# Kernel tuning notes

Measured on AMD Instinct MI355X. Metric: run time of the kernel, lower is better.

Reference implementation:

```python
"""One inference step of a hybrid diffusion / flow-matching backbone (context-as-prefix, adaLN).

Each of the DEPTH layers runs three token mixers in parallel on the same RMS-normalised,
adaLN-modulated input, all fed by ONE combined input projection:
  A) 2-D neighbourhood attention over the latent grid (8 heads x 64) with a learned per-head
     relative-position bias; latent queries additionally attend to ALL context keys in the same softmax.
  B) multi-scale pooling mixer (4 channel groups, centred mean windows 2/4/8/16, minus token).
  C) Conformer convolution module (GLU -> depthwise conv width 31 -> LayerNorm -> swish).
Each branch is projected to D_MODEL, merged with per-channel sigmoid gates (from the input), then one
output projection; gated residual; then a SwiGLU FFN sub-layer; one final RMSNorm.
Context tokens use c_ctx for modulation and only see context tokens; latent tokens use c.

Inputs:
  x_prompt (BATCH, SEQ, D_MODEL)        context tokens of new requests (group i)
  x_sample (DEC_BATCH, DEC_SEQ, D_MODEL) noisy latent tokens (group ii), grid width GRID_W
  cache_k, cache_v (DEC_BATCH, DEPTH, PAST_LEN, NA_HEADS, NA_HEAD_DIM) cached context keys / values
  c (DEC_BATCH, D_MODEL) conditioning vectors; c_ctx (D_MODEL,) learned context conditioning
  followed by the per-layer weights (stacked over DEPTH) and final_g.
Output tuple:
  (y_prompt (BATCH, SEQ, D_MODEL),
   y_sample (DEC_BATCH, DEC_SEQ, D_MODEL),
   new_k (BATCH, DEPTH, SEQ, NA_HEADS, NA_HEAD_DIM),
   new_v (BATCH, DEPTH, SEQ, NA_HEADS, NA_HEAD_DIM))
"""
import jax, jax.numpy as jnp
from jax import lax
import numpy as np

D_MODEL = 1024
BATCH = 16
SEQ = 256
DEPTH = 4
DEC_BATCH = 2
DEC_SEQ = 1024
PAST_LEN = 256

GRID_W = 64
NA_HEADS = 8
NA_HEAD_DIM = D_MODEL // 16
NA_WIDTH = NA_HEADS * NA_HEAD_DIM
NA_KH = 8
NA_KW = 16
POOL_WINDOWS = (2, 4, 8, 16)
POOL_GROUPS = 4
POOL_WIDTH = D_MODEL // 4
POOL_GROUP_DIM = POOL_WIDTH // POOL_GROUPS
CONV_WIDTH = D_MODEL // 4
CONV_K = 31
N_BRANCH = 3
N_IN = 3 * NA_WIDTH + POOL_WIDTH + 2 * CONV_WIDTH + N_BRANCH * D_MODEL
FFN_HIDDEN = ((8 * D_MODEL + 3 * 256 - 1) // (3 * 256)) * 256
N_MOD = 6
EPS = 1e-6
NEG_INF = -1e30


def _rmsnorm(x, g):
    xf = x.astype(jnp.float32)
    y = xf * lax.rsqrt(jnp.mean(xf * xf, axis=-1, keepdims=True) + EPS)
    return (y * g.astype(jnp.float32)).astype(x.dtype)


def _layernorm(x, g, b):
    xf = x.astype(jnp.float32)
    mu = jnp.mean(xf, axis=-1, keepdims=True)
    xc = xf - mu
    y = xc * lax.rsqrt(jnp.mean(xc * xc, axis=-1, keepdims=True) + EPS)
    return (y * g.astype(jnp.float32) + b.astype(jnp.float32)).astype(x.dtype)


def _modulation(cond, w_mod, b_mod):
    m = jax.nn.silu(cond) @ w_mod + b_mod
    return jnp.split(m[:, None, :], N_MOD, axis=-1)


def _split_in(u):
    B, L, _ = u.shape
    bounds = np.cumsum([NA_WIDTH, NA_WIDTH, NA_WIDTH, POOL_WIDTH, 2 * CONV_WIDTH]).tolist()
    q, k, v, p_in, c_in, g_in = jnp.split(u, bounds, axis=-1)
    shp = (B, L, NA_HEADS, NA_HEAD_DIM)
    return q.reshape(shp), k.reshape(shp), v.reshape(shp), p_in, c_in, g_in


def _context_attention(q, k, v):
    B, L, H, dh = q.shape
    s = jnp.einsum('bqhd,bkhd->bhqk', q, k).astype(jnp.float32) * (dh ** -0.5)
    p = jax.nn.softmax(s, axis=-1).astype(v.dtype)
    return jnp.einsum('bhqk,bkhd->bqhd', p, v).reshape(B, L, H * dh)


def _neighbourhood_attention(q, k, v, k_ctx, v_ctx, rpb):
    B, L, H, dh = q.shape
    rows = L // GRID_W
    kh = min(NA_KH, rows)
    r = jnp.arange(rows)
    row_start = jnp.clip(r - kh // 2, 0, rows - kh)
    row_idx = row_start[:, None] + jnp.arange(kh)[None, :]
    c = jnp.arange(GRID_W)
    col_start = jnp.clip(c - NA_KW // 2, 0, GRID_W - NA_KW)
    col_in = (c[None, :] >= col_start[:, None]) & (c[None, :] < col_start[:, None] + NA_KW)
    qg = q.reshape(B, rows, GRID_W, H, dh)
    kg = k.reshape(B, rows, GRID_W, H, dh)[:, row_idx]
    vg = v.reshape(B, rows, GRID_W, H, dh)[:, row_idx]
    scale = dh ** -0.5
    s_loc = jnp.einsum('brqhd,brjkhd->bhrqjk', qg, kg).astype(jnp.float32) * scale
    ri = (row_idx - r[:, None]) + NA_KH - 1
    ci = jnp.clip(c[None, :] - c[:, None], -(NA_KW - 1), NA_KW - 1) + NA_KW - 1
    bias = rpb[:, ri[:, None, :, None], ci[None, :, None, :]]
    s_loc = jnp.where(col_in[None, None, None, :, None, :],
                      s_loc + bias[None].astype(jnp.float32), NEG_INF)
    s_ctx = jnp.einsum('brqhd,bchd->bhrqc', qg, k_ctx).astype(jnp.float32) * scale
    n_loc = kh * GRID_W
    s = jnp.concatenate([s_loc.reshape(B, H, rows, GRID_W, n_loc), s_ctx], axis=-1)
    p = jax.nn.softmax(s, axis=-1)
    p_loc = p[..., :n_loc].reshape(B, H, rows, GRID_W, kh, GRID_W).astype(v.dtype)
    p_ctx = p[..., n_loc:].astype(v.dtype)
    o = (jnp.einsum('bhrqjk,brjkhd->brqhd', p_loc, vg)
         + jnp.einsum('bhrqc,bchd->brqhd', p_ctx, v_ctx))
    return o.reshape(B, L, H * dh)


def _pool_mixer(p_in, w_pool, pool_scale):
    B, L, C = p_in.shape
    pf = p_in.astype(jnp.float32)
    cs = jnp.concatenate([jnp.zeros((B, 1, C), jnp.float32), lax.cumsum(pf, axis=1)], axis=1)
    t = jnp.arange(L)
    outs = []
    for g, w in enumerate(POOL_WINDOWS):
        lo = jnp.clip(t - w // 2, 0, L)
        hi = jnp.clip(t - w // 2 + w, 0, L)
        seg = cs[:, :, g * POOL_GROUP_DIM:(g + 1) * POOL_GROUP_DIM]
        cnt = (hi - lo).astype(jnp.float32)[None, :, None]
        outs.append((seg[:, hi] - seg[:, lo]) / cnt)
    pooled = (jnp.concatenate(outs, axis=-1) - pf).astype(p_in.dtype)
    y = jnp.einsum('blgc,gcd->blgd', pooled.reshape(B, L, POOL_GROUPS, POOL_GROUP_DIM), w_pool)
    return y.reshape(B, L, POOL_WIDTH) * pool_scale


def _conv_mixer(c_in, w_dw, b_dw, conv_norm_g, conv_norm_b):
    a, g = jnp.split(c_in, 2, axis=-1)
    h = a * jax.nn.sigmoid(g)
    h = lax.conv_general_dilated(h, w_dw[:, None, :], window_strides=(1,),
                                 padding=[(CONV_K // 2, CONV_K // 2)],
                                 dimension_numbers=('NWC', 'WIO', 'NWC'),
                                 feature_group_count=CONV_WIDTH) + b_dw
    h = _layernorm(h, conv_norm_g, conv_norm_b)
    return jax.nn.silu(h)


def _layer(x, mod, k_ctx, v_ctx, norm1_g, norm2_g, w_in, b_gate, rpb, w_oa, w_pool, pool_scale,
           w_ob, w_dw, b_dw, conv_norm_g, conv_norm_b, w_oc, w_out, w_gu, w_down):
    shift1, scale1, gate1, shift2, scale2, gate2 = mod
    B, L, D = x.shape
    h = _rmsnorm(x, norm1_g) * (1 + scale1) + shift1
    u = h @ w_in
    q, k, v, p_in, c_in, g_in = _split_in(u)
    if k_ctx is None:
        y_a = _context_attention(q, k, v)
        kv_out = (k, v)
    else:
        y_a = _neighbourhood_attention(q, k, v, k_ctx, v_ctx, rpb)
        kv_out = None
    y_a = y_a @ w_oa
    y_b = _pool_mixer(p_in, w_pool, pool_scale) @ w_ob
    y_c = _conv_mixer(c_in, w_dw, b_dw, conv_norm_g, conv_norm_b) @ w_oc
    gates = jax.nn.sigmoid(g_in + b_gate).reshape(B, L, N_BRANCH, D)
    merged = gates[:, :, 0] * y_a + gates[:, :, 1] * y_b + gates[:, :, 2] * y_c
    x = x + gate1 * (merged @ w_out)
    h2 = _rmsnorm(x, norm2_g) * (1 + scale2) + shift2
    a, b = jnp.split(h2 @ w_gu, 2, axis=-1)
    x = x + gate2 * ((jax.nn.silu(a) * b) @ w_down)
    return x, kv_out


def setup_inputs(seed: int = 0) -> dict:
    key = jax.random.key(seed)
    ks = jax.random.split(key, 32)

    def nrm(k, shape, scale):
        return scale * jax.random.normal(k, shape, jnp.float32)

    D = D_MODEL
    kv_shape = (DEC_BATCH, DEPTH, PAST_LEN, NA_HEADS, NA_HEAD_DIM)
    return {
        "x_prompt": nrm(ks[0], (BATCH, SEQ, D), 1.0),
        "x_sample": nrm(ks[1], (DEC_BATCH, DEC_SEQ, D), 1.0),
        "cache_k": nrm(ks[2], kv_shape, 1.0),
        "cache_v": nrm(ks[3], kv_shape, 1.0),
        "c": nrm(ks[4], (DEC_BATCH, D), 1.0),
        "c_ctx": nrm(ks[5], (D,), 1.0),
        "w_mod": nrm(ks[6], (DEPTH, D, N_MOD * D), 0.5 * D ** -0.5),
        "b_mod": nrm(ks[7], (DEPTH, N_MOD * D), 0.02),
        "norm1_g": 1.0 + nrm(ks[8], (DEPTH, D), 0.05),
        "norm2_g": 1.0 + nrm(ks[9], (DEPTH, D), 0.05),
        "w_in": nrm(ks[10], (DEPTH, D, N_IN), D ** -0.5),
        "b_gate": nrm(ks[11], (DEPTH, N_BRANCH * D), 0.02),
        "rpb": nrm(ks[12], (DEPTH, NA_HEADS, 2 * NA_KH - 1, 2 * NA_KW - 1), 0.1),
        "w_oa": nrm(ks[13], (DEPTH, NA_WIDTH, D), NA_WIDTH ** -0.5),
        "w_pool": nrm(ks[14], (DEPTH, POOL_GROUPS, POOL_GROUP_DIM, POOL_GROUP_DIM), POOL_GROUP_DIM ** -0.5),
        "pool_scale": 1.0 + nrm(ks[15], (DEPTH, POOL_WIDTH), 0.05),
        "w_ob": nrm(ks[16], (DEPTH, POOL_WIDTH, D), POOL_WIDTH ** -0.5),
        "w_dw": nrm(ks[17], (DEPTH, CONV_K, CONV_WIDTH), CONV_K ** -0.5),
        "b_dw": nrm(ks[18], (DEPTH, CONV_WIDTH), 0.02),
        "conv_norm_g": 1.0 + nrm(ks[19], (DEPTH, CONV_WIDTH), 0.05),
        "conv_norm_b": nrm(ks[20], (DEPTH, CONV_WIDTH), 0.02),
        "w_oc": nrm(ks[21], (DEPTH, CONV_WIDTH, D), CONV_WIDTH ** -0.5),
        "w_out": nrm(ks[22], (DEPTH, D, D), D ** -0.5),
        "w_gu": nrm(ks[23], (DEPTH, D, 2 * FFN_HIDDEN), D ** -0.5),
        "w_down": nrm(ks[24], (DEPTH, FFN_HIDDEN, D), FFN_HIDDEN ** -0.5),
        "final_g": 1.0 + nrm(ks[25], (D,), 0.05),
    }


def reference(x_prompt, x_sample, cache_k, cache_v, c, c_ctx, w_mod, b_mod, norm1_g, norm2_g,
              w_in, b_gate, rpb, w_oa, w_pool, pool_scale, w_ob, w_dw, b_dw, conv_norm_g,
              conv_norm_b, w_oc, w_out, w_gu, w_down, final_g):
    xp = x_prompt
    xs = x_sample
    ks_out, vs_out = [], []
    for l in range(DEPTH):
        prm = dict(norm1_g=norm1_g[l], norm2_g=norm2_g[l], w_in=w_in[l], b_gate=b_gate[l],
                   rpb=rpb[l], w_oa=w_oa[l], w_pool=w_pool[l], pool_scale=pool_scale[l],
                   w_ob=w_ob[l], w_dw=w_dw[l], b_dw=b_dw[l], conv_norm_g=conv_norm_g[l],
                   conv_norm_b=conv_norm_b[l], w_oc=w_oc[l], w_out=w_out[l], w_gu=w_gu[l],
                   w_down=w_down[l])
        mod_ctx = _modulation(c_ctx[None, :], w_mod[l], b_mod[l])
        mod_lat = _modulation(c, w_mod[l], b_mod[l])
        xp, kv = _layer(xp, mod_ctx, None, None, **prm)
        xs, _ = _layer(xs, mod_lat, cache_k[:, l], cache_v[:, l], **prm)
        ks_out.append(kv[0])
        vs_out.append(kv[1])
    y_prompt = _rmsnorm(xp, final_g)
    y_sample = _rmsnorm(xs, final_g)
    new_k = jnp.stack(ks_out, axis=1)
    new_v = jnp.stack(vs_out, axis=1)
    return (y_prompt, y_sample, new_k, new_v)
```

## Files before the change

kernel.hip:

```cpp
#include <hip/hip_runtime.h>
#include <cstdio>
#include <cstdint>

#ifndef MK_PER_PHASE
#define MK_PER_PHASE 0
#endif

#ifndef MK_REPEAT
#define MK_REPEAT 0
#endif
#define MK_REPS(bit) ((MK_REPEAT >> (bit)) & 1 ? 2 : 1)
#ifndef MK_VAR
#define MK_VAR 0
#endif

constexpr int D = 1024, MP = 4096, MS = 2048, M = MP + MS, DEPTH = 4;
constexpr int NIN = 5376, FFN = 2816, NGU = 2 * FFN, NMOD = 6 * D;
constexpr int NAW = 512, PW = 256, CW = 256, CONVK = 31;
constexpr float EPS = 1e-6f;
constexpr float LOG2E = 1.4426950408889634f;
constexpr float QSCALE = 0.125f * LOG2E;

constexpr size_t MiB = 1u << 20;
constexpr size_t WS_CTL = 0, CTL_ZERO_BYTES = 5 * MiB / 4;
// ... 520 lines not shown
struct StageRegs { u32x4 kv[4], vv[4]; };
__device__ __forceinline__ void attn_stage_load(StageRegs& R, const bf16_t* ksrc, const bf16_t* vsrc, int vld, int nkeys, int tid) {
    const int nch = nkeys * 8, sh = nkeys == 256 ? 5 : 3;
#pragma unroll
    for (int i = 0; i < 4; ++i) { int q = tid + 512 * i; q = q < nch ? q : nch - 1;
        R.kv[i] = *(const u32x4*)(ksrc + (size_t)(q >> 3) * NAW + 8 * (q & 7));
        R.vv[i] = *(const u32x4*)(vsrc + (size_t)(q >> sh) * vld + 8 * (q & ((1 << sh) - 1))); }
}
__device__ __forceinline__ void attn_stage_store(const StageRegs& R, int nkeys, LAS unsigned char* kl, LAS unsigned char* vl, int tid) {
    const int nch = nkeys * 8, sh = nkeys == 256 ? 5 : 3;
#pragma unroll
    for (int i = 0; i < 4; ++i) { const int q = tid + 512 * i; if (q < nch) {
        const int key = q >> 3, c = q & 7, d = q >> sh, cv = q & ((1 << sh) - 1);
        *(LAS u32x4*)(kl + key * 128 + ((c ^ (key & 7)) << 4)) = R.kv[i];
        *(LAS u32x4*)(vl + d * 512 + ((cv ^ (d & 15)) << 4)) = R.vv[i]; } }
}
__device__ __forceinline__ void attn_lds_frag(KVFrag& f, const LAS unsigned char* kl, const LAS unsigned char* vl, int kt, int r32, int hf) {
    const int key = 32 * kt + r32;
#pragma unroll
    for (int s = 0; s < 4; ++s) f.k[s] = *(const LAS bf16x8*)(kl + key * 128 + (((2 * s + hf) ^ (key & 7)) << 4));
#pragma unroll
    for (int dt = 0; dt < 2; ++dt)
#pragma unroll
        for (int ks = 0; ks < 2; ++ks) { const int d = 32 * dt + r32; f.v[dt][ks] = *(const LAS bf16x8*)(vl + d * 512 + (((4 * kt + 2 * ks + hf) ^ (d & 15)) << 4)); }
}
__device__ __forceinline__ void attn_prompt_lds(const AttnPtrs& P, const LAS unsigned char* kl, const LAS unsigned char* vl, int bh, int qt, int lane) {
    const int r32 = lane & 31, hf = lane >> 5, b = bh >> 3, h = bh & 7;
    const int qrow = b * 256 + qt * 32 + r32;
    bf16x8 qf[4];
#pragma unroll
    for (int s = 0; s < 4; ++s) qf[s] = *(const bf16x8*)(P.Q + (size_t)qrow * NAW + h * 64 + 16 * s + 8 * hf);
    AttnState st; st.m = -1e30f; st.l = 0.f;
#pragma unroll
    for (int i = 0; i < 16; ++i) { st.o0[i] = 0.f; st.o1[i] = 0.f; }
    KVFrag fa, fb;
    attn_lds_frag(fa, kl, vl, 0, r32, hf);
#pragma unroll 1
    for (int t = 0; t < 8; t += 2) {
        attn_lds_frag(fb, kl, vl, t + 1, r32, hf);
        attn_tile(st, qf, fa, false, nullptr, 0, 0, 0);
        if (t + 2 < 8) attn_lds_frag(fa, kl, vl, t + 2, r32, hf);
        attn_tile(st, qf, fb, false, nullptr, 0, 0, 0);
    }
    attn_store(st, P.Abr + (size_t)qrow * D + h * 64, hf);
}
constexpr int ATT_PART_FLOATS = 34 * 64;
__device__ __forceinline__ void attn_sample_block(const AttnPtrs& P, LAS unsigned char* kl, LAS unsigned char* vl, const LAS float* rpl, LAS float* parts, int blk, int wave, int lane) {
    const int r32 = lane & 31, hf = lane >> 5, tid = wave * 64 + lane;
    const int bs = blk >> 6, h = (blk >> 3) & 7, i2 = (blk & 7) * 2;
    const int u = wave >> 1, half = wave & 1, r = i2 + (u >> 1), qh = u & 1;
    const int qrow = MP + bs * 1024 + r * 64 + qh * 32 + r32;
    const int cq = qh * 32 + r32; int cs = cq - 8; cs = cs < 0 ? 0 : (cs > 48 ? 48 : cs);
    int rs = r - 4; rs = rs < 0 ? 0 : (rs > 8 ? 8 : rs);
    int rs0 = i2 - 4; rs0 = rs0 < 0 ? 0 : (rs0 > 8 ? 8 : rs0);
    int rs1 = i2 - 3; rs1 = rs1 < 0 ? 0 : (rs1 > 8 ? 8 : rs1);
    const int nstage = rs1 != rs0 ? 4 : 3;
    const bf16_t* kloc = P.K + (size_t)(MP + bs * 1024) * NAW + h * 64;
    const bf16_t* vloc = P.Vt + VT_SAMPLE_OFF + (size_t)((bs * 8 + h) * 64) * 1024;
    bf16x8 qf[4];
#pragma unroll
    for (int s = 0; s < 4; ++s) qf[s] = *(const bf16x8*)(P.Q + (size_t)qrow * NAW + h * 64 + 16 * s + 8 * hf);
    AttnState st; st.m = -1e30f; st.l = 0.f;
#pragma unroll
    for (int i = 0; i < 16; ++i) { st.o0[i] = 0.f; st.o1[i] = 0.f; }
    LAS float* part = parts + u * ATT_PART_FLOATS;
    StageRegs R;
    attn_stage_load(R, P.Kc + (size_t)(bs * 256) * NAW + h * 64, P.Vtc + (size_t)((bs * 8 + h) * 64) * 256, 256, 256, tid);
#pragma unroll 1
    for (int sg = 0; sg < nstage; ++sg) {
        if (sg) __syncthreads();
        const int row0 = rs0 + 4 * (sg - 1);
        attn_stage_store(R, sg == 3 ? 64 : 256, kl, vl, tid);
        { const int sn = sg + 1 < nstage ? sg + 1 : 1, rown = rs0 + 4 * (sn - 1);
          attn_stage_load(R, kloc + (size_t)(rown * 64) * NAW, vloc + rown * 64, 1024, sn == 3 ? 64 : 256, tid); }
        LDS_WAIT(); __syncthreads();
        KVFrag f;
        if (sg == 0) {
#pragma unroll 1
            for (int kt = 4 * half; kt < 4 * half + 4; ++kt) { attn_lds_frag(f, kl, vl, kt, r32, hf); attn_tile(st, qf, f, false, nullptr, 0, 0, 0); }
        } else {
            const int nt = sg == 3 ? 2 : 8;
#pragma unroll 1
            for (int kt = half * (nt >> 1); kt < (half + 1) * (nt >> 1); ++kt) {
                const int jr = row0 + (kt >> 1), ch = kt & 1;
                if (jr < rs || jr >= rs + 8) continue;
                attn_lds_frag(f, kl, vl, kt, r32, hf);
                attn_tile(st, qf, f, true, rpl + (h * 15 + (jr - r + 7)) * 31, cq, cs, ch * 32 + 4 * hf);
            }
        }
    }
    if (half == 1) {
#pragma unroll
        for (int i = 0; i < 16; ++i) { part[i * 64 + lane] = st.o0[i]; part[(16 + i) * 64 + lane] = st.o1[i]; }
        part[32 * 64 + lane] = st.m; part[33 * 64 + lane] = st.l;
    }
    LDS_WAIT(); __syncthreads();
    if (half == 0) {
        const float m1 = part[32 * 64 + lane], l1 = part[33 * 64 + lane];
        const float mn = fmaxf(st.m, m1), a0 = __builtin_amdgcn_exp2f(st.m - mn), a1 = __builtin_amdgcn_exp2f(m1 - mn);
        st.l = st.l * a0 + l1 * a1;
#pragma unroll
        for (int i = 0; i < 16; ++i) { st.o0[i] = st.o0[i] * a0 + part[i * 64 + lane] * a1; st.o1[i] = st.o1[i] * a0 + part[(16 + i) * 64 + lane] * a1; }
        attn_store(st, P.Abr + (size_t)qrow * D + h * 64, hf);
    }
}

struct PcPtrs { const bf16_t *Pin, *Cin; const float *wdw, *bdw, *cng, *cnb; bf16_t* Abr; };
__device__ __forceinline__ f32x4 ld_bf4(const bf16_t* p) { const u32x2 w = *(const u32x2*)p; return (f32x4){bf_lo(w.x), bf_hi(w.x), bf_lo(w.y), bf_hi(w.y)}; }
__device__ __forceinline__ f32x4 up_bf4(u32x2 w) { return (f32x4){bf_lo(w.x), bf_hi(w.x), bf_lo(w.y), bf_hi(w.y)}; }
__device__ __forceinline__ void pool_unit(const PcPtrs& P, int unit, int lane) {
    const int row0 = unit * 8;
    const int L = row0 < MP ? 256 : 1024;
    const int sb = row0 < MP ? (row0 & ~255) : MP + ((row0 - MP) & ~1023);
    const int hw = 1 << (lane >> 4);
    const int t0 = row0 - sb;
    u32x2 pv[24];
#pragma unroll
    for (int i = 0; i < 24; ++i) { int t = t0 - 8 + i; t = t < 0 ? 0 : (t > L - 1 ? L - 1 : t); pv[i] = *(const u32x2*)(P.Pin + (size_t)(sb + t) * PW + 4 * lane); }
#pragma unroll
    for (int tt = 0; tt < 8; ++tt) {
        f32x4 sum = {0.f, 0.f, 0.f, 0.f}; float cnt = 0.f;
#pragma unroll
        for (int o = -8; o < 8; ++o) {
            const int t = t0 + tt + o;
            const bool in = (o >= -hw) && (o < hw) && (t >= 0) && (t < L);
            const f32x4 v = up_bf4(pv[tt + o + 8]);
            sum += in ? v : (f32x4){0.f, 0.f, 0.f, 0.f}; cnt += in ? 1.f : 0.f;
        }
        const f32x4 r = sum * __builtin_amdgcn_rcpf(cnt) - up_bf4(pv[tt + 8]);
        u32x2 w; w.x = pk2(r[0], r[1]); w.y = pk2(r[2], r[3]);
        *(u32x2*)(P.Abr + (size_t)(row0 + tt) * D + 512 + 4 * lane) = w;
    }
}
__device__ __forceinline__ void conv_unit(const PcPtrs& P, const LAS float* wl, int unit, int lane) {
    constexpr int T = 8;
    const int row0 = unit * T;
    const int L = row0 < MP ? 256 : 1024;
    const int sb = row0 < MP ? (row0 & ~255) : MP + ((row0 - MP) & ~1023);
    const int t0 = row0 - sb;
    f32x4 acc[T];
    const f32x4 bias = *(const f32x4*)(P.bdw + 4 * lane);
#pragma unroll
    for (int tt = 0; tt < T; ++tt) acc[tt] = bias;
#pragma unroll 1
    for (int c = 0; c < 2; ++c) {
        u32x2 ar[20], gr[20];
#pragma unroll
        for (int i = 0; i < 20; ++i) {
            const int t = t0 - 15 + 20 * c + i;
            const bool ok = (t >= 0) && (t < L);
            const bf16_t* p = P.Cin + (size_t)(sb + (ok ? t : 0)) * 512 + 4 * lane;
            ar[i] = *(const u32x2*)p; gr[i] = *(const u32x2*)(p + 256);
            if (!ok) { ar[i] = (u32x2){0u, 0u}; }
        }
#pragma unroll
        for (int g4 = 0; g4 < 5; ++g4) {
            const int s0 = 20 * c + 4 * g4;
            f32x4 tp[11];
#pragma unroll
            for (int q = 0; q < 11; ++q) tp[q] = *(const LAS f32x4*)(wl + (s0 + q) * CW + 4 * lane);
#pragma unroll
            for (int i = 0; i < 4; ++i) {
                const f32x4 a = up_bf4(ar[4 * g4 + i]), g = up_bf4(gr[4 * g4 + i]);
                f32x4 hh;
#pragma unroll
                for (int e = 0; e < 4; ++e) hh[e] = a[e] * sigmoidf_(g[e]);
#pragma unroll
                for (int tt = 0; tt < T; ++tt) acc[tt] += hh * tp[i - tt + 7];
            }
            asm volatile("" ::: "memory");
        }
    }
    const f32x4 lg = *(const f32x4*)(P.cng + 4 * lane), lb = *(const f32x4*)(P.cnb + 4 * lane);
    float s1[T], s2[T];
#pragma unroll
    for (int tt = 0; tt < T; ++tt) s1[tt] = (acc[tt][0] + acc[tt][1]) + (acc[tt][2] + acc[tt][3]);
#pragma unroll
    for (int o = 1; o < 64; o <<= 1)
#pragma unroll
        for (int tt = 0; tt < T; ++tt) s1[tt] += __shfl_xor(s1[tt], o);
#pragma unroll
    for (int tt = 0; tt < T; ++tt) { const float mu = s1[tt] * (1.0f / CW); acc[tt] = acc[tt] - mu; s2[tt] = (acc[tt][0] * acc[tt][0] + acc[tt][1] * acc[tt][1]) + (acc[tt][2] * acc[tt][2] + acc[tt][3] * acc[tt][3]); }
#pragma unroll
    for (int o = 1; o < 64; o <<= 1)
#pragma unroll
        for (int tt = 0; tt < T; ++tt) s2[tt] += __shfl_xor(s2[tt], o);
#pragma unroll
    for (int tt = 0; tt < T; ++tt) {
        const float rstd = 1.0f / sqrtf(s2[tt] * (1.0f / CW) + EPS);
        f32x4 y = acc[tt] * rstd * lg + lb;
#pragma unroll
        for (int e = 0; e < 4; ++e) y[e] = y[e] * sigmoidf_(y[e]);
        u32x2 o; o.x = pk2(y[0], y[1]); o.y = pk2(y[2], y[3]);
        *(u32x2*)(P.Abr + (size_t)(row0 + tt) * D + 768 + 4 * lane) = o;
    }
}

#define XB_TMO      128
#define XB_XCNT(j)  (256  + 64 * (j))
#define XB_XSUB(j)  (1280 + 64 * (j))
#define XB_XGEN(j)  (2304 + 64 * (j))
#define XB_TOP      3328
#define XB_TOPGEN   3392
#define XCD_BAR_WORDS 3456
#define XB_SPIN_CAP (1u << 18)
__device__ __forceinline__ unsigned xb_ld(unsigned* p)              { return __hip_atomic_load(p, __ATOMIC_RELAXED, __HIP_MEMORY_SCOPE_AGENT); }
__device__ __forceinline__ unsigned xb_add(unsigned* p, unsigned v) { return __hip_atomic_fetch_add(p, v, __ATOMIC_RELAXED, __HIP_MEMORY_SCOPE_AGENT); }
__device__ __forceinline__ unsigned xb_xcc_id() { return (unsigned)__builtin_amdgcn_s_getreg((3 << 11) | 20) & 0xFu; }
#define XB_SPIN(cond, bar) do { unsigned _sp = 0; while (cond) { __builtin_amdgcn_s_sleep(1); \
    if ((++_sp & 255u) == 0u) { if (xb_ld(&(bar)[XB_TMO])) break; if (_sp > XB_SPIN_CAP) { atomicAdd(&(bar)[XB_TMO], 1u); break; } } } } while (0)
struct XcdBarrier { unsigned* bar; unsigned x; unsigned nloc, nx; };
__device__ __forceinline__ XcdBarrier xcd_barrier_post(unsigned* bar) {
    XcdBarrier b; b.bar = bar; b.x = xb_xcc_id(); b.nloc = 0u; b.nx = 0u;
    if (threadIdx.x == 0) (void)xb_add(&bar[XB_XCNT(b.x)], 1u);
    return b;
}
__device__ __forceinline__ void xcd_barrier_complete(unsigned* bar, unsigned x, unsigned& nloc, unsigned& nx) {
    const unsigned G = gridDim.x * gridDim.y * gridDim.z;
    unsigned sum, cnt, mine, sp = 0u;
    for (;;) {
        sum = 0u; cnt = 0u; mine = 0u;
#pragma unroll
        for (unsigned j = 0; j < 16; ++j) { const unsigned c = xb_ld(&bar[XB_XCNT(j)]); sum += c; cnt += (c > 0u) ? 1u : 0u; mine = (j == x) ? c : mine; }
        if (sum == G) break;
        __builtin_amdgcn_s_sleep(1);
        if ((++sp & 255u) == 0u) { if (xb_ld(&bar[XB_TMO])) break; if (sp > XB_SPIN_CAP) { atomicAdd(&bar[XB_TMO], 1u); break; } }
    }
    nloc = mine > 0u ? mine : 1u; nx = cnt > 0u ? cnt : 1u;
}
__device__ __forceinline__ void xcd_barrier(XcdBarrier& b) {
    asm volatile("s_waitcnt vmcnt(0)" ::: "memory");
    __syncthreads();
    if (threadIdx.x == 0) {
        unsigned* bar = b.bar;
        __builtin_amdgcn_s_waitcnt(0);
        unsigned nloc = b.nloc, nx = b.nx;
        if (nloc == 0u) { xcd_barrier_complete(bar, b.x, nloc, nx); b.nloc = nloc; b.nx = nx; }
        const unsigned old = xb_add(&bar[XB_XSUB(b.x)], 1u);
        const unsigned gen = old / nloc;
        if (old + 1u == (gen + 1u) * nloc) {
            __builtin_amdgcn_fence(__ATOMIC_RELEASE, "agent");
            asm volatile("s_waitcnt vmcnt(0)" ::: "memory");
            const unsigned og = xb_add(&bar[XB_TOP], 1u);
            const unsigned tg = og / nx;
            if (og + 1u == (tg + 1u) * nx) xb_add(&bar[XB_TOPGEN], 1u);
            else XB_SPIN(xb_ld(&bar[XB_TOPGEN]) == tg, bar);
            __builtin_amdgcn_fence(__ATOMIC_ACQUIRE, "agent");
            xb_add(&bar[XB_XGEN(b.x)], 1u);
            asm volatile("s_waitcnt vmcnt(0)" ::: "memory");
        } else {
            XB_SPIN(xb_ld(&bar[XB_XGEN(b.x)]) == gen, bar);
            __builtin_amdgcn_fence(__ATOMIC_ACQUIRE, "agent");
            asm volatile("s_waitcnt vmcnt(0)" ::: "memory");
        }
    }
    __syncthreads();
}

constexpr int TP_PITCH = 65, TP_BYTES = 64 * TP_PITCH * 4;
template <bool WITH_C, bool GU_PERM>
__device__ __forceinline__ void transpose_item(const float* W, int N, bf16_t* WT, int ldt, int kcol0, LAS float* scr, int item, int lane,
                                               const float* shraw  , const float* shb  , float* csum  ) {
    const int nblk = N / 64, kb = item / nblk, nb = item % nblk, k0 = 64 * kb, n0 = 64 * nb;
    {
        const int r4 = lane >> 4, c4 = lane & 15;
        f32x4 v[16];
#pragma unroll
        for (int i = 0; i < 16; ++i) v[i] = __builtin_nontemporal_load((const f32x4*)(W + (size_t)(k0 + 4 * i + r4) * N + n0 + 4 * c4));
#pragma unroll
        for (int i = 0; i < 16; ++i) { LAS float* p = scr + (4 * i + r4) * TP_PITCH + 4 * c4; p[0] = v[i][0]; p[1] = v[i][1]; p[2] = v[i][2]; p[3] = v[i][3]; }
    }
    const int c = lane & 7, nn = lane >> 3;
    f32x4 sh[3][2];
    if (WITH_C) {
#pragma unroll
        for (int r = 0; r < 3; ++r)
#pragma unroll
            for (int h = 0; h < 2; ++h) sh[r][h] = *(const f32x4*)(shraw + (size_t)r * NMOD + k0 + 8 * c + 4 * h) + *(const f32x4*)(shb + k0 + 8 * c + 4 * h);
    }
    LDS_WAIT(); asm volatile("" ::: "memory");
#pragma unroll
    for (int j = 0; j < 8; ++j) {
        const int n = 8 * j + nn; const LAS float* s = scr + (8 * c) * TP_PITCH + n;
        float w[8];
#pragma unroll
        for (int q = 0; q < 8; ++q) w[q] = s[q * TP_PITCH];
        u32x4 o; o.x = pk2(w[0], w[1]); o.y = pk2(w[2], w[3]); o.z = pk2(w[4], w[5]); o.w = pk2(w[6], w[7]);
        int nrow = n0 + n;
        if (GU_PERM) nrow = nrow < FFN ? ((nrow >> 7) * 256 + (nrow & 127)) : (((nrow - FFN) >> 7) * 256 + 128 + ((nrow - FFN) & 127));
        *(u32x4*)(WT + (size_t)nrow * ldt + kcol0 + k0 + 8 * c) = o;
        if (WITH_C) {
            float d0 = 0.f, d1 = 0.f, d2 = 0.f;
#pragma unroll
            for (int q = 0; q < 8; ++q) { d0 += sh[0][q >> 2][q & 3] * w[q]; d1 += sh[1][q >> 2][q & 3] * w[q]; d2 += sh[2][q >> 2][q & 3] * w[q]; }
#pragma unroll
            for (int x = 1; x < 8; x <<= 1) { d0 += __shfl_xor(d0, x); d1 += __shfl_xor(d1, x); d2 += __shfl_xor(d2, x); }
            if (c == 0) { atomicAdd(csum + n0 + n, d0); atomicAdd(csum + N + n0 + n, d1); atomicAdd(csum + 2 * N + n0 + n, d2); }
        }
    }
    LDS_WAIT(); asm volatile("" ::: "memory");
}

constexpr int NWAVES = 8;
constexpr int LDS_BYTES = 163840;
static_assert(8 * TP_BYTES <= LDS_BYTES, "LDS map");
constexpr int NPHASE = 2 + 6 * DEPTH + 1;

struct Args {
    const float* in[26]; float* out; unsigned char* ws; int ph_lo, ph_hi;
};

__global__ void __launch_bounds__(NWAVES * 64, 2) fwd_kernel(Args args) {
    extern __shared__ __attribute__((aligned(16))) unsigned char lds_raw[];
    LAS unsigned char* lds = (LAS unsigned char*)lds_raw;
    const int tid = threadIdx.x, lane = tid & 63, wave = __builtin_amdgcn_readfirstlane(tid >> 6);
    const int G = gridDim.x, bx = blockIdx.x;
    const int vcu = (G % 8 == 0) ? (bx % 8) * (G / 8) + bx / 8 : bx;
    const int gw = vcu * NWAVES + wave, NGW = G * NWAVES;
    unsigned char* ws = args.ws;
    float* ctlf = (float*)(ws + WS_CTL);
    const float* x_prompt = args.in[0]; const float* x_sample = args.in[1]; const float* cache_k = args.in[2]; const float* cache_v = args.in[3];
    const float* cvec = args.in[4]; const float* c_ctx = args.in[5]; const float* w_mod = args.in[6]; const float* b_mod = args.in[7];
    const float* norm1_g = args.in[8]; const float* norm2_g = args.in[9]; const float* w_in = args.in[10]; const float* b_gate = args.in[11];
    const float* rpb = args.in[12]; const float* w_oa = args.in[13]; const float* w_pool = args.in[14]; const float* pool_scale = args.in[15];
    const float* w_ob = args.in[16]; const float* w_dw = args.in[17]; const float* b_dw = args.in[18]; const float* conv_norm_g = args.in[19];
    const float* conv_norm_b = args.in[20]; const float* w_oc = args.in[21]; const float* w_out = args.in[22]; const float* w_gu = args.in[23];
    const float* w_down = args.in[24]; const float* final_g = args.in[25];
    float* MODRAW = ctlf + CF_MODRAW; float* C1 = ctlf + CF_C1; float* C2 = ctlf + CF_C2; float* RSS = ctlf + CF_RSS;
    float* MODT = (float*)(ws + WS_MODT);
    bf16_t* WIN = (bf16_t*)(ws + WS_WIN); bf16_t* WGU = (bf16_t*)(ws + WS_WGU); bf16_t* WDN = (bf16_t*)(ws + WS_WDN); bf16_t* WBR = (bf16_t*)(ws + WS_WBR); bf16_t* WOUT = (bf16_t*)(ws + WS_WOUT);
    float* X = (float*)(ws + WS_X); bf16_t* XG = (bf16_t*)(ws + WS_XG);
    bf16_t* Qb = (bf16_t*)(ws + WS_Q); bf16_t* Kb = (bf16_t*)(ws + WS_K); bf16_t* VT = (bf16_t*)(ws + WS_VT); bf16_t* KC = (bf16_t*)(ws + WS_KC); bf16_t* VTC = (bf16_t*)(ws + WS_VTC);
    bf16_t* PIN = (bf16_t*)(ws + WS_PIN); bf16_t* CIN = (bf16_t*)(ws + WS_CIN); bf16_t* GT = (bf16_t*)(ws + WS_G); bf16_t* ABR = (bf16_t*)(ws + WS_ABR);
    float* MF = (float*)(ws + WS_MF); bf16_t* MB = (bf16_t*)(ws + WS_MB); bf16_t* ACT = (bf16_t*)(ws + WS_ACT);

#if !MK_PER_PHASE
    XcdBarrier bar = xcd_barrier_post((unsigned*)(ws + WS_CTL) + CW_BAR);
#define GRID_BAR() xcd_barrier(bar)
#else
#define GRID_BAR() do {} while (0)
#endif
    const int lo = args.ph_lo, hi = args.ph_hi;
#define IN(k) (lo <= (k) && (k) < hi)
#define SEAM(k) do { if (IN(k) && IN((k) + 1)) GRID_BAR(); } while (0)

    for (int rep_ = 0; rep_ < MK_REPS(4); ++rep_) { if (rep_) GRID_BAR();
    float* MODRAW_W = rep_ ? MF : MODRAW; float* C1_W = rep_ ? MF + DEPTH * 3 * NMOD : C1; float* C2_W = rep_ ? MF + DEPTH * 3 * (NMOD + NIN) : C2;
    if (IN(0)) {
        LAS float* sil = (LAS float*)lds; LAS float* red = (LAS float*)(lds + 16384);
        for (int i = tid; i < 3 * D; i += NWAVES * 64) { const float s = i < D ? c_ctx[i] : cvec[i - D]; sil[i] = s * sigmoidf_(s); }
        __syncthreads();
        for (int it = vcu; it < DEPTH * 24 * 8; it += G) {
            const int l = it / 192, rem = it % 192, nc = rem >> 3, kq = rem & 7, k0 = kq * 128 + wave * 16, n0 = nc * 256 + 4 * lane;
            const float* wp = w_mod + ((size_t)l * D + k0) * NMOD + n0;
            f32x4 w[16];
#pragma unroll
            for (int kk = 0; kk < 16; ++kk) w[kk] = __builtin_nontemporal_load((const f32x4*)(wp + (size_t)kk * NMOD));
            f32x4 a0 = {0.f, 0.f, 0.f, 0.f}, a1 = a0, a2 = a0;
#pragma unroll
            for (int kk = 0; kk < 16; ++kk) { a0 += sil[k0 + kk] * w[kk]; a1 += sil[D + k0 + kk] * w[kk]; a2 += sil[2 * D + k0 + kk] * w[kk]; }
#pragma unroll
            for (int e = 0; e < 4; ++e) { red[(wave * 12 + e) * 64 + lane] = a0[e]; red[(wave * 12 + 4 + e) * 64 + lane] = a1[e]; red[(wave * 12 + 8 + e) * 64 + lane] = a2[e]; }
            __syncthreads();
            for (int o = tid; o < 12 * 64; o += NWAVES * 64) {
                float s = 0.f;
#pragma unroll
                for (int ww = 0; ww < 8; ++ww) s += red[ww * 768 + o];
                const int q = o >> 6, ln = o & 63, r = q >> 2, e = q & 3;
                atomicAdd(MODRAW_W + (size_t)(l * 3 + r) * NMOD + nc * 256 + 4 * ln + e, s);
            }
            __syncthreads();
        }
    }
    SEAM(0);

    if (IN(1)) {
        LAS float* scr = (LAS float*)(lds + wave * TP_BYTES);
        constexpr int I_IN = 16 * (NIN / 64), I_GU = 16 * (NGU / 64), I_DN = (FFN / 64) * 16, I_OUT = 16 * 16, I_OA = 8 * 16, I_OC = 4 * 16;
        constexpr int I_LAYER = I_IN + I_GU + I_DN + I_OUT + I_OA + I_OC;
        constexpr int I_T = DEPTH * I_LAYER;
        constexpr int I_OB = DEPTH * 16 * 4 * 8;
        constexpr int I_X = M;
        constexpr int I_KC = DEPTH * 2 * 256;
        constexpr int I_VC = DEPTH * 2 * 8 * 4;
        constexpr int I_MT = DEPTH * 3 * 6 * 4;
        constexpr int I_ALL = I_T + I_OB + I_X + I_KC + I_VC + I_MT;
        for (int it0 = gw; it0 < I_ALL; it0 += NGW) {
            int it = it0;
            if (it < I_T) {
                const int l = it / I_LAYER; int r = it % I_LAYER;
                const float* shraw1 = MODRAW + (size_t)(l * 3) * NMOD;
                const float* shraw2 = MODRAW + (size_t)(l * 3) * NMOD + 3 * D;
                if (r < I_IN) { transpose_item<true, false>(w_in + (size_t)l * D * NIN, NIN, WIN + (size_t)l * NIN * D, D, 0, scr, r, lane, shraw1, b_mod + (size_t)l * NMOD, C1_W + (size_t)(l * 3) * NIN); continue; } r -= I_IN;
                if (r < I_GU) { transpose_item<true, true>(w_gu + (size_t)l * D * NGU, NGU, WGU + (size_t)l * NGU * D, D, 0, scr, r, lane, shraw2, b_mod + (size_t)l * NMOD + 3 * D, C2_W + (size_t)(l * 3) * NGU); continue; } r -= I_GU;
                if (r < I_DN) { transpose_item<false, false>(w_down + (size_t)l * FFN * D, D, WDN + (size_t)l * D * FFN, FFN, 0, scr, r, lane, nullptr, nullptr, nullptr); continue; } r -= I_DN;
                if (r < I_OUT) { transpose_item<false, false>(w_out + (size_t)l * D * D, D, WOUT + (size_t)l * D * D, D, 0, scr, r, lane, nullptr, nullptr, nullptr); continue; } r -= I_OUT;
                if (r < I_OA) { transpose_item<false, false>(w_oa + (size_t)l * NAW * D, D, WBR + (size_t)l * D * D, D, 0, scr, r, lane, nullptr, nullptr, nullptr); continue; } r -= I_OA;
                transpose_item<false, false>(w_oc + (size_t)l * CW * D, D, WBR + (size_t)l * D * D, D, 768, scr, r, lane, nullptr, nullptr, nullptr);
                continue;
            }
            it -= I_T;
            if (it < I_OB) {
                const int l = it / 512, rem = it % 512, nch = rem >> 5, g = (rem >> 3) & 3, cc = rem & 7, n = nch * 64 + lane;
                float a[8];
#pragma unroll
                for (int c = 0; c < 8; ++c) a[c] = 0.f;
                const float* wp = w_pool + ((size_t)(l * 4 + g) * 64 + cc * 8) * 64;
                for (int d = 0; d < 64; ++d) {
                    const float wb = w_ob[((size_t)l * PW + g * 64 + d) * D + n] * pool_scale[l * PW + g * 64 + d];
#pragma unroll
                    for (int c = 0; c < 8; ++c) a[c] += wp[c * 64 + d] * wb;
                }
                u32x4 o; o.x = pk2(a[0], a[1]); o.y = pk2(a[2], a[3]); o.z = pk2(a[4], a[5]); o.w = pk2(a[6], a[7]);
                *(u32x4*)(WBR + ((size_t)l * D + n) * D + 512 + g * 64 + cc * 8) = o;
                continue;
            }
            it -= I_OB;
            if (it < I_X) {
                const int row = it, mr = row < MP ? 0 : 1 + ((row - MP) >> 10);
                const float* xr = row < MP ? x_prompt + (size_t)row * D : x_sample + (size_t)(row - MP) * D;
                float ss = 0.f;
#pragma unroll
                for (int j = 0; j < 4; ++j) {
                    const int col = 256 * j + 4 * lane;
                    const f32x4 v = *(const f32x4*)(xr + col);
                    *(f32x4*)(X + (size_t)row * D + col) = v;
                    ss += (v[0] * v[0] + v[1] * v[1]) + (v[2] * v[2] + v[3] * v[3]);
                    const f32x4 sc = *(const f32x4*)(MODRAW + (size_t)mr * NMOD + D + col) + *(const f32x4*)(b_mod + D + col);
                    const f32x4 gg = *(const f32x4*)(norm1_g + col) * (sc + 1.0f);
                    const f32x4 xs = v * gg;
                    u32x2 o; o.x = pk2(xs[0], xs[1]); o.y = pk2(xs[2], xs[3]);
                    *(u32x2*)(XG + (size_t)row * D + col) = o;
                }
                ss = wave_sum(ss);
                if (lane == 0) RSS[row] = ss;
                continue;
            }
            it -= I_X;
            if (it < I_KC) {
                const int l = it / 512, bs = (it >> 8) & 1, key = it & 255;
                const float* src = cache_k + (((size_t)(bs * DEPTH + l) * 256 + key) * 512) + 8 * lane;
                const f32x4 a = *(const f32x4*)src, b = *(const f32x4*)(src + 4);
                *(u32x4*)(KC + (((size_t)(l * 2 + bs) * 256 + key) * 512) + 8 * lane) = pk8(a, b);
                continue;
            }
            it -= I_KC;
            if (it < I_VC) {
                const int l = it / 64, bs = (it >> 5) & 1, h = (it >> 2) & 7, kb = it & 3, key = kb * 64 + lane;
                const float* src = cache_v + (((size_t)(bs * DEPTH + l) * 256 + key) * 512) + h * 64;
                bf16_t* dst = VTC + ((size_t)((l * 2 + bs) * 8 + h) * 64) * 256 + pos_of_key(key);
#pragma unroll
                for (int d4 = 0; d4 < 16; ++d4) {
                    const f32x4 v = *(const f32x4*)(src + 4 * d4);
                    const unsigned w0 = pk2(v[0], v[1]), w1 = pk2(v[2], v[3]);
                    dst[(size_t)(4 * d4 + 0) * 256] = (bf16_t)(w0 & 0xffff); dst[(size_t)(4 * d4 + 1) * 256] = (bf16_t)(w0 >> 16);
                    dst[(size_t)(4 * d4 + 2) * 256] = (bf16_t)(w1 & 0xffff); dst[(size_t)(4 * d4 + 3) * 256] = (bf16_t)(w1 >> 16);
                }
                continue;
            }
            it -= I_VC;
            {
                const int q = it & 3, which = (it >> 2) % 6, lr = it / 24, l = lr / 3, col = q * 256 + 4 * lane;
                const float* mraw = MODRAW + (size_t)lr * NMOD; const float* bm = b_mod + (size_t)l * NMOD;
                f32x4 v;
                if (which == 0) v = *(const f32x4*)(norm1_g + (size_t)l * D + col) * (*(const f32x4*)(mraw + D + col) + *(const f32x4*)(bm + D + col) + 1.0f);
                else if (which == 1) v = *(const f32x4*)(mraw + col) + *(const f32x4*)(bm + col);
                else if (which == 2) v = *(const f32x4*)(mraw + 2 * D + col) + *(const f32x4*)(bm + 2 * D + col);
                else if (which == 3) v = *(const f32x4*)(norm2_g + (size_t)l * D + col) * (*(const f32x4*)(mraw + 4 * D + col) + *(const f32x4*)(bm + 4 * D + col) + 1.0f);
                else if (which == 4) v = *(const f32x4*)(mraw + 3 * D + col) + *(const f32x4*)(bm + 3 * D + col);
                else v = *(const f32x4*)(mraw + 5 * D + col) + *(const f32x4*)(bm + 5 * D + col);
                *(f32x4*)(MODT + ((size_t)lr * 6 + which) * D + col) = v;
            }
        }
        LDS_WAIT(); __syncthreads();
    }
    }
    SEAM(1);

    for (int l = 0; l < DEPTH; ++l) {
        const int p0 = 2 + 6 * l;
        const float* modt_l = MODT + (size_t)l * 3 * 6 * D;
        for (int rep_ = 0; rep_ < MK_REPS(0); ++rep_) { if (rep_) GRID_BAR();
        if (IN(p0)) {
            pg8::Gemm g{XG, WIN + (size_t)l * NIN * D, D, D};
            pg8::TileOrder S; S.init(M, NIN, D, G, bx);
            EpiIn E{RSS + (size_t)(2 * l) * M, C1 + (size_t)(l * 3) * NIN, b_gate + (size_t)l * 3072, Qb, Kb, VT, PIN, CIN, GT,
                    args.out + OUT_K + (size_t)l * 256 * 512, args.out + OUT_V + (size_t)l * 256 * 512};
            pg8::gemm_phase<EpiIn, pg8::TileOrder>(lds, g, S, E);
        }
        }
        SEAM(p0);
        for (int rep_ = 0; rep_ < MK_REPS(1); ++rep_) { if (rep_) GRID_BAR();
        if (IN(p0 + 1)) {
            AttnPtrs AP{Qb, Kb, VT, KC + (size_t)l * 2 * 256 * 512, VTC + (size_t)l * 2 * 8 * 64 * 256, ABR};
            PcPtrs PP{PIN, CIN, w_dw + (size_t)l * CONVK * CW, b_dw + (size_t)l * CW, conv_norm_g + (size_t)l * CW, conv_norm_b + (size_t)l * CW, ABR};
            int lane_p = lane; asm volatile("" : "+v"(lane_p));
            if (vcu < 128) {
                LAS float* rpl = (LAS float*)(lds + 1024); LAS float* parts = (LAS float*)(lds + 16384);
                LAS unsigned char* kl = lds + 53248; LAS unsigned char* vl = kl + PA_K_BYTES;
                const float* rpb_l = rpb + (size_t)l * 8 * 15 * 31;
                for (int i = wave * 64 + lane_p; i < 8 * 15 * 31; i += NWAVES * 64) rpl[i] = rpb_l[i] * LOG2E;
                if (!(rep_ && MK_VAR == 1)) attn_sample_block(AP, kl, vl, rpl, parts, vcu, wave, lane_p);
                { const int pu = vcu * NWAVES + wave; if (pu < 768 && !(rep_ && (MK_VAR == 4 || MK_VAR == 5))) pool_unit(PP, pu, lane_p); }
            } else {
                LAS float* wl = (LAS float*)lds; LAS unsigned char* kl = lds + 49152; LAS unsigned char* vl = kl + PA_K_BYTES;
                const int bh = vcu - 128;
                for (int i = wave * 64 + lane_p; i < 47 * CW / 4; i += NWAVES * 64) { const int j = i / (CW / 4) - 7;
                    *(LAS f32x4*)(wl + 4 * i) = (j >= 0 && j < CONVK) ? *(const f32x4*)(PP.wdw + 4 * (i - 7 * (CW / 4))) : (f32x4){0.f, 0.f, 0.f, 0.f}; }
                { StageRegs R; attn_stage_load(R, AP.K + (size_t)((bh >> 3) * 256) * NAW + (bh & 7) * 64, AP.Vt + (size_t)(bh * 64) * 256, 256, 256, wave * 64 + lane_p); attn_stage_store(R, 256, kl, vl, wave * 64 + lane_p); }
                LDS_WAIT(); __syncthreads();
                if (!(rep_ && (MK_VAR == 2 || MK_VAR == 5))) attn_prompt_lds(AP, kl, vl, bh, wave, lane_p);
                { const int it = bh * NWAVES + wave;
                    if (it < 768) { if (!(rep_ && (MK_VAR == 3 || MK_VAR == 5))) conv_unit(PP, wl, it, lane_p); } }
            }
            __syncthreads();
        }
        }
        SEAM(p0 + 1);
        const int t192 = (bx & 7) * 32 + (bx >> 3), pm192 = t192 >> 3, pn192 = t192 & 7;
        const bool has192 = (G == 256);
        for (int rep_ = 0; rep_ < MK_REPS(2); ++rep_) { if (rep_) GRID_BAR();
        if (IN(p0 + 2)) {
            EpiBranch192 E{GT, MB};
            if (has192) g192::gemm<EpiBranch192>(lds, ABR, D, WBR + (size_t)l * D * D, D, pm192, pn192, 16, E);
        }
        }
        SEAM(p0 + 2);
        for (int rep_ = 0; rep_ < MK_REPS(5); ++rep_) { if (rep_) GRID_BAR();
        if (IN(p0 + 3)) {
            EpiRes192 E{rep_ ? MF : X, rep_ ? ACT : XG, modt_l + 2 * D, modt_l + 3 * D, rep_ ? (float*)ABR : RSS + (size_t)(2 * l + 1) * M};
            if (has192) g192::gemm<EpiRes192>(lds, MB, D, WOUT + (size_t)l * D * D, D, pm192, pn192, 16, E);
        }
        }
        SEAM(p0 + 3);
        for (int rep_ = 0; rep_ < MK_REPS(3); ++rep_) { if (rep_) GRID_BAR();
        if (IN(p0 + 4)) {
            pg8::Gemm g{XG, WGU + (size_t)l * NGU * D, D, D};
            pg8::TileOrderGU S; S.init(M, NGU, D, G, bx);
            EpiGU E{RSS + (size_t)(2 * l + 1) * M, C2 + (size_t)(l * 3) * NGU, ACT};
            pg8::gemm_phase<EpiGU, pg8::TileOrderGU>(lds, g, S, E);
        }
        }
        SEAM(p0 + 4);
        for (int rep_ = 0; rep_ < MK_REPS(6); ++rep_) { if (rep_) GRID_BAR();
        if (IN(p0 + 5)) {
            EpiRes192 E{rep_ ? MF : X, rep_ ? MB : XG, modt_l + 5 * D, MODT + (size_t)((l + 1) % DEPTH) * 3 * 6 * D, rep_ ? (float*)ABR : RSS + (size_t)(2 * l + 2) * M};
            if (has192) g192::gemm<EpiRes192>(lds, ACT, FFN, WDN + (size_t)l * D * FFN, FFN, pm192, pn192, FFN / 64, E);
        }
        }
        SEAM(p0 + 5);
    }
    if (IN(NPHASE - 1)) {
        for (int row = gw; row < M; row += NGW) {
            const float rinv = 1.0f / sqrtf(RSS[(size_t)8 * M + row] * (1.0f / D) + EPS);
#pragma unroll
            for (int j = 0; j < 4; ++j) {
                const int col = 256 * j + 4 * lane;
                const f32x4 v = *(const f32x4*)(X + (size_t)row * D + col) * rinv * *(const f32x4*)(final_g + col);
                __builtin_nontemporal_store(v, (f32x4*)(args.out + OUT_Y + (size_t)row * D + col));
            }
        }
    }
#undef IN
#undef SEAM
}

extern "C" void kernel_launch(void* const* d_in, const int* in_sizes, int n_in, void* d_out, int out_size, void* d_ws, size_t ws_size, hipStream_t stream) {
    static int grid = 0;
    if (grid == 0) {
        if (n_in != 26 || ws_size < WS_END) { fprintf(stderr, "kernel_launch: expected 26 inputs and >= %zu bytes of workspace; got %d, %zu\n", (size_t)WS_END, n_in, ws_size); grid = -1; return; }
        int dev = 0, cus = 0;
        if (hipGetDevice(&dev) != hipSuccess || hipDeviceGetAttribute(&cus, hipDeviceAttributeMultiprocessorCount, dev) != hipSuccess) { grid = -1; return; }
        if (hipFuncSetAttribute((const void*)fwd_kernel, hipFuncAttributeMaxDynamicSharedMemorySize, LDS_BYTES) != hipSuccess) { fprintf(stderr, "kernel_launch: hipFuncSetAttribute failed\n"); grid = -1; return; }
        (void)hipGetLastError();
        grid = cus;
    }
    if (grid < 0) return;
    (void)hipMemsetAsync((char*)d_ws + WS_CTL, 0, CTL_ZERO_BYTES, stream);
    Args a{};
    for (int i = 0; i < 26; ++i) a.in[i] = (const float*)d_in[i];
    a.out = (float*)d_out; a.ws = (unsigned char*)d_ws;
#if MK_PER_PHASE
    for (int p = 0; p < NPHASE; ++p) { a.ph_lo = p; a.ph_hi = p + 1; hipLaunchKernelGGL(fwd_kernel, dim3(grid), dim3(NWAVES * 64), LDS_BYTES, stream, a); }
#else
    a.ph_lo = 0; a.ph_hi = NPHASE;
    hipLaunchKernelGGL(fwd_kernel, dim3(grid), dim3(NWAVES * 64), LDS_BYTES, stream, a);
#endif
}
```

Baseline: 1.358 ms.

## Defer later-layer weight transposes into idle blocks of the previous gate-up GEMM phase

After: 1.327 ms. 2.2% less time.

```diff
diff --git a/kernel.hip b/kernel.hip
--- a/kernel.hip
+++ b/kernel.hip
@@ -846,6 +846,20 @@
 }
 
 constexpr int NWAVES = 8;
+constexpr int I_IN = 16 * (NIN / 64), I_GU = 16 * (NGU / 64), I_DN = (FFN / 64) * 16, I_OUT = 16 * 16, I_OA = 8 * 16, I_OC = 4 * 16;
+constexpr int I_LAYER = I_IN + I_GU + I_DN + I_OUT + I_OA + I_OC;
+#ifndef MK_TAIL
+#define MK_TAIL I_LAYER
+#endif
+constexpr int I_TAIL = MK_TAIL, I_HEAD = I_LAYER - I_TAIL;
+#define TRANSPOSE_LAYER_ITEM(l_, r0_, scr_, lane_) do { const int tl_ = (l_); int tr_ = (r0_); \
+        const float* shraw1_ = MODRAW + (size_t)(tl_ * 3) * NMOD; const float* shraw2_ = MODRAW + (size_t)(tl_ * 3) * NMOD + 3 * D; \
+        if (tr_ < I_IN) { transpose_item<true, false>(w_in + (size_t)tl_ * D * NIN, NIN, WIN + (size_t)tl_ * NIN * D, D, 0, scr_, tr_, lane_, shraw1_, b_mod + (size_t)tl_ * NMOD, C1 + (size_t)(tl_ * 3) * NIN); break; } tr_ -= I_IN; \
+        if (tr_ < I_GU) { transpose_item<true, true>(w_gu + (size_t)tl_ * D * NGU, NGU, WGU + (size_t)tl_ * NGU * D, D, 0, scr_, tr_, lane_, shraw2_, b_mod + (size_t)tl_ * NMOD + 3 * D, C2 + (size_t)(tl_ * 3) * NGU); break; } tr_ -= I_GU; \
+        if (tr_ < I_DN) { transpose_item<false, false>(w_down + (size_t)tl_ * FFN * D, D, WDN + (size_t)tl_ * D * FFN, FFN, 0, scr_, tr_, lane_, nullptr, nullptr, nullptr); break; } tr_ -= I_DN; \
+        if (tr_ < I_OUT) { transpose_item<false, false>(w_out + (size_t)tl_ * D * D, D, WOUT + (size_t)tl_ * D * D, D, 0, scr_, tr_, lane_, nullptr, nullptr, nullptr); break; } tr_ -= I_OUT; \
+        if (tr_ < I_OA) { transpose_item<false, false>(w_oa + (size_t)tl_ * NAW * D, D, WBR + (size_t)tl_ * D * D, D, 0, scr_, tr_, lane_, nullptr, nullptr, nullptr); break; } tr_ -= I_OA; \
+        transpose_item<false, false>(w_oc + (size_t)tl_ * CW * D, D, WBR + (size_t)tl_ * D * D, D, 768, scr_, tr_, lane_, nullptr, nullptr, nullptr); } while (0)
 constexpr int LDS_BYTES = 163840;
 static_assert(8 * TP_BYTES <= LDS_BYTES, "LDS map");
 constexpr int NPHASE = 2 + 6 * DEPTH + 1;
@@ -920,9 +934,7 @@
 
     if (IN(1)) {
         LAS float* scr = (LAS float*)(lds + wave * TP_BYTES);
-        constexpr int I_IN = 16 * (NIN / 64), I_GU = 16 * (NGU / 64), I_DN = (FFN / 64) * 16, I_OUT = 16 * 16, I_OA = 8 * 16, I_OC = 4 * 16;
-        constexpr int I_LAYER = I_IN + I_GU + I_DN + I_OUT + I_OA + I_OC;
-        constexpr int I_T = DEPTH * I_LAYER;
+        constexpr int I_T = I_LAYER + (DEPTH - 1) * I_HEAD;
         constexpr int I_OB = DEPTH * 16 * 4 * 8;
         constexpr int I_X = M;
         constexpr int I_KC = DEPTH * 2 * 256;
@@ -932,15 +944,8 @@
         for (int it0 = gw; it0 < I_ALL; it0 += NGW) {
             int it = it0;
             if (it < I_T) {
-                const int l = it / I_LAYER; int r = it % I_LAYER;
-                const float* shraw1 = MODRAW + (size_t)(l * 3) * NMOD;
-                const float* shraw2 = MODRAW + (size_t)(l * 3) * NMOD + 3 * D;
-                if (r < I_IN) { transpose_item<true, false>(w_in + (size_t)l * D * NIN, NIN, WIN + (size_t)l * NIN * D, D, 0, scr, r, lane, shraw1, b_mod + (size_t)l * NMOD, C1_W + (size_t)(l * 3) * NIN); continue; } r -= I_IN;
-                if (r < I_GU) { transpose_item<true, true>(w_gu + (size_t)l * D * NGU, NGU, WGU + (size_t)l * NGU * D, D, 0, scr, r, lane, shraw2, b_mod + (size_t)l * NMOD + 3 * D, C2_W + (size_t)(l * 3) * NGU); continue; } r -= I_GU;
-                if (r < I_DN) { transpose_item<false, false>(w_down + (size_t)l * FFN * D, D, WDN + (size_t)l * D * FFN, FFN, 0, scr, r, lane, nullptr, nullptr, nullptr); continue; } r -= I_DN;
-                if (r < I_OUT) { transpose_item<false, false>(w_out + (size_t)l * D * D, D, WOUT + (size_t)l * D * D, D, 0, scr, r, lane, nullptr, nullptr, nullptr); continue; } r -= I_OUT;
-                if (r < I_OA) { transpose_item<false, false>(w_oa + (size_t)l * NAW * D, D, WBR + (size_t)l * D * D, D, 0, scr, r, lane, nullptr, nullptr, nullptr); continue; } r -= I_OA;
-                transpose_item<false, false>(w_oc + (size_t)l * CW * D, D, WBR + (size_t)l * D * D, D, 768, scr, r, lane, nullptr, nullptr, nullptr);
+                if (it < I_LAYER) TRANSPOSE_LAYER_ITEM(0, it, scr, lane);
+                else if constexpr (I_HEAD > 0) { const int q = it - I_LAYER; TRANSPOSE_LAYER_ITEM(1 + q / I_HEAD, q % I_HEAD, scr, lane); }
                 continue;
             }
             it -= I_T;
@@ -1083,6 +1088,13 @@
             pg8::TileOrderGU S; S.init(M, NGU, D, G, bx);
             EpiGU E{RSS + (size_t)(2 * l + 1) * M, C2 + (size_t)(l * 3) * NGU, ACT};
             pg8::gemm_phase<EpiGU, pg8::TileOrderGU>(lds, g, S, E);
+            if (I_TAIL > 0 && l + 1 < DEPTH && G == 256 && bx >= 32) {
+                int lane_b = lane; asm volatile("" : "+v"(lane_b));
+                LAS float* scr = (LAS float*)(lds + wave * TP_BYTES);
+#pragma unroll 1
+                for (int r = I_HEAD + (bx - 32) * NWAVES + wave; r < I_LAYER; r += 224 * NWAVES) TRANSPOSE_LAYER_ITEM(l + 1, r, scr, lane_b);
+                LDS_WAIT(); __syncthreads();
+            }
         }
         }
         SEAM(p0 + 4);
```
